# Optimization experiments

Measured on AMD Instinct MI355X. Metric: run time of the kernel, lower is better.

## Reference

```python
"""One inference step of a chunk-causal hybrid streaming encoder (YOCO-style dual path).

Trunk (DEPTH layers, each a single pre-RMSNorm mixer sub-layer with residual add):
  layers 0..N_A_LAYERS-1 : Griffin/Hawk recurrent block. Combined input projection -> [x branch | SiLU gate],
                           width-4 causal depthwise conv, RG-LRU scan, gate multiply, output projection.
  shared K/V             : computed ONCE from the residual stream after the last A layer (own RMSNorm gain,
                           one K/V projection, per-head RMS key norm); every B layer reads it.
  layers N_A_LAYERS..    : sliding-window GQA with learned per-head sinks (gpt-oss style), QK-norm, NoPE.
                           Input projection -> [queries | SiLU gate], output projection. Window 128 rounded
                           to whole chunks: a frame in chunk c reads chunks c-2, c-1, c (banded blocks).

Inputs:
  x_prompt    (BATCH, SEQ, D_MODEL)           first SEQ frames of BATCH new streams (positions 0..SEQ-1)
  x_sample    (DEC_BATCH, DEC_SEQ, D_MODEL)   next frames of DEC_BATCH running streams (positions PAST_LEN..)
  state_conv  (N_A_LAYERS, DEC_BATCH, CONV_W-1, D_RNN)  last 3 conv-input rows per A layer
  state_rglru (N_A_LAYERS, DEC_BATCH, D_RNN)            RG-LRU hidden state per A layer
  cache_k_win (DEC_BATCH, WINDOW, N_KV, HEAD_DIM)       shared (key-normed) K rows of the last WINDOW frames
  cache_v_win (DEC_BATCH, WINDOW, N_KV, HEAD_DIM)       shared V rows of the last WINDOW frames
  followed by the weights.

Output tuple:
  (y_prompt    (BATCH, SEQ, D_MODEL),
   y_sample    (DEC_BATCH, DEC_SEQ, D_MODEL),
   conv_prompt (N_A_LAYERS, BATCH, CONV_W-1, D_RNN),
   h_prompt    (N_A_LAYERS, BATCH, D_RNN),
   k_prompt    (BATCH, WINDOW, N_KV, HEAD_DIM),
   v_prompt    (BATCH, WINDOW, N_KV, HEAD_DIM),
   conv_sample (N_A_LAYERS, DEC_BATCH, CONV_W-1, D_RNN),
   h_sample    (N_A_LAYERS, DEC_BATCH, D_RNN),
   k_sample    (DEC_BATCH, WINDOW, N_KV, HEAD_DIM),
   v_sample    (DEC_BATCH, WINDOW, N_KV, HEAD_DIM))
"""
import jax, jax.numpy as jnp
from jax import lax

D_MODEL = 1024
BATCH = 16
SEQ = 2048
DEPTH = 2
DEC_BATCH = 32
DEC_SEQ = 64

CHUNK = 64
N_A_LAYERS = DEPTH // 2
N_B_LAYERS = DEPTH - N_A_LAYERS
D_RNN = D_MODEL
GATE_BLOCK = 256
N_GATE_BLOCKS = D_RNN // GATE_BLOCK
CONV_W = 4
LRU_C = 8.0
HEAD_DIM = 64
N_HEADS = D_MODEL // HEAD_DIM
N_KV = 2
GROUP = N_HEADS // N_KV
WINDOW = 128
WIN_CHUNKS = WINDOW // CHUNK
EPS = 1e-6
NEG = -1e30


def _rmsnorm(x, g):
    xf = x.astype(jnp.float32)
    y = xf * lax.rsqrt(jnp.mean(xf * xf, axis=-1, keepdims=True) + EPS)
    return (y * g.astype(jnp.float32)).astype(x.dtype)


def _causal_conv(u, buf, w, b):
    t = u.shape[1]
    up = jnp.concatenate([buf.astype(u.dtype), u], axis=1)
    out = b
    for j in range(CONV_W):
        out = out + w[j] * up[:, j:j + t]
    return out, up[:, -(CONV_W - 1):]


def _block_diag(u, w, b):
    bsz, t, _ = u.shape
    ub = u.reshape(bsz, t, N_GATE_BLOCKS, GATE_BLOCK)
    return jnp.einsum('btnc,ncd->btnd', ub, w).reshape(bsz, t, D_RNN) + b


def _rglru(u, h0, w_gx, b_gx, w_ga, b_ga, lam):
    uf = u.astype(jnp.float32)
    i_t = jax.nn.sigmoid(_block_diag(u, w_gx, b_gx).astype(jnp.float32))
    r_t = jax.nn.sigmoid(_block_diag(u, w_ga, b_ga).astype(jnp.float32))
    log_a = LRU_C * r_t * jax.nn.log_sigmoid(lam.astype(jnp.float32))
    a = jnp.exp(log_a)
    mult = jnp.sqrt(-jnp.expm1(2.0 * log_a))
    bx = mult * i_t * uf
    bx = bx.at[:, 0].add(a[:, 0] * h0.astype(jnp.float32))

    def combine(l, r):
        return (l[0] * r[0], r[0] * l[1] + r[1])

    _, h = lax.associative_scan(combine, (a, bx), axis=1)
    return h, h[:, -1]


def _layer_a(x, conv_buf, h0, norm_g, w_in, cw, cb, w_gx, b_gx, w_ga, b_ga, lam, w_out):
    u = _rmsnorm(x, norm_g) @ w_in
    xb, gate = jnp.split(u, 2, axis=-1)
    xc, new_buf = _causal_conv(xb, conv_buf, cw, cb)
    h, h_last = _rglru(xc, h0, w_gx, b_gx, w_ga, b_ga, lam)
    y = (h * jax.nn.silu(gate.astype(jnp.float32))).astype(x.dtype) @ w_out
    return x + y, new_buf.astype(conv_buf.dtype), h_last.astype(h0.dtype)


def _shared_kv(x, norm_g, w_kv, k_norm):
    bsz, t, _ = x.shape
    kv = _rmsnorm(x, norm_g) @ w_kv
    k, v = jnp.split(kv, 2, axis=-1)
    k = _rmsnorm(k.reshape(bsz, t, N_KV, HEAD_DIM), k_norm)
    v = v.reshape(bsz, t, N_KV, HEAD_DIM)
    return k, v


def _sink_attention(q, k, v, sink, valid):
    s = jnp.einsum('bnqhgd,bnkhd->bnhgqk', q.astype(jnp.float32), k.astype(jnp.float32))
    s = s * (HEAD_DIM ** -0.5)
    s = jnp.where(valid[None, :, None, None, None, :], s, NEG)
    sk = sink.astype(jnp.float32).reshape(1, 1, N_KV, GROUP, 1, 1)
    m = jnp.maximum(jnp.max(s, axis=-1, keepdims=True), sk)
    p = jnp.exp(s - m)
    denom = jnp.sum(p, axis=-1, keepdims=True) + jnp.exp(sk - m)
    return jnp.einsum('bnhgqk,bnkhd->bnqhgd', p / denom, v.astype(jnp.float32))


def _band_attend(q, k, v, sink):
    bsz, s = q.shape[:2]
    nc = s // CHUNK
    qc = q.reshape(bsz, nc, CHUNK, N_KV, GROUP, HEAD_DIM)
    pad = ((0, 0), (WINDOW, 0), (0, 0), (0, 0))
    kp = jnp.pad(k, pad).reshape(bsz, nc + WIN_CHUNKS, CHUNK, N_KV, HEAD_DIM)
    vp = jnp.pad(v, pad).reshape(bsz, nc + WIN_CHUNKS, CHUNK, N_KV, HEAD_DIM)
    kb = jnp.concatenate([kp[:, j:j + nc] for j in range(WIN_CHUNKS + 1)], axis=2)
    vb = jnp.concatenate([vp[:, j:j + nc] for j in range(WIN_CHUNKS + 1)], axis=2)
    key_pos = (jnp.arange(nc)[:, None] * CHUNK
               + jnp.arange((WIN_CHUNKS + 1) * CHUNK)[None, :] - WINDOW)
    o = _sink_attention(qc, kb, vb, sink, key_pos >= 0)
    return o.reshape(bsz, s, N_HEADS * HEAD_DIM)


def _step_attend(q, k_all, v_all, sink):
    bsz, t = q.shape[:2]
    qc = q.reshape(bsz, 1, t, N_KV, GROUP, HEAD_DIM)
    valid = jnp.ones((1, k_all.shape[1]), dtype=bool)
    o = _sink_attention(qc, k_all[:, None], v_all[:, None], sink, valid)
    return o.reshape(bsz, t, N_HEADS * HEAD_DIM)


def _layer_b(x, k_att, v_att, is_prompt, norm_g, w_in, q_norm, sink, w_out):
    bsz, t, _ = x.shape
    u = _rmsnorm(x, norm_g) @ w_in
    q, gate = jnp.split(u, 2, axis=-1)
    q = _rmsnorm(q.reshape(bsz, t, N_HEADS, HEAD_DIM), q_norm)
    if is_prompt:
        o = _band_attend(q, k_att, v_att, sink)
    else:
        o = _step_attend(q, k_att, v_att, sink)
    y = (o * jax.nn.silu(gate.astype(jnp.float32))).astype(x.dtype) @ w_out
    return x + y


def _trunk(x, conv_state, h_state, k_cache, v_cache, is_prompt, params):
    (norm_a, w_in_a, conv_w, conv_b, w_gate_x, b_gate_x, w_gate_a, b_gate_a, lru_lambda,
     w_out_a, norm_kv, w_kv, k_norm, norm_b, w_in_b, q_norm, sinks, w_out_b) = params
    new_conv, new_h = [], []
    k_att = v_att = k_buf = v_buf = None
    for layer in range(DEPTH):
        if layer < N_A_LAYERS:
            i = layer
            x, cbuf, hl = _layer_a(x, conv_state[i], h_state[i], norm_a[i], w_in_a[i], conv_w[i],
                                   conv_b[i], w_gate_x[i], b_gate_x[i], w_gate_a[i], b_gate_a[i],
                                   lru_lambda[i], w_out_a[i])
            new_conv.append(cbuf)
            new_h.append(hl)
        else:
            if layer == N_A_LAYERS:
                k_new, v_new = _shared_kv(x, norm_kv, w_kv, k_norm)
                if is_prompt:
                    k_att, v_att = k_new, v_new
                else:
                    k_att = jnp.concatenate([k_cache.astype(k_new.dtype), k_new], axis=1)
                    v_att = jnp.concatenate([v_cache.astype(v_new.dtype), v_new], axis=1)
                k_buf, v_buf = k_att[:, -WINDOW:], v_att[:, -WINDOW:]
            j = layer - N_A_LAYERS
            x = _layer_b(x, k_att, v_att, is_prompt, norm_b[j], w_in_b[j], q_norm[j], sinks[j],
                         w_out_b[j])
    return x, jnp.stack(new_conv), jnp.stack(new_h), k_buf, v_buf


def setup_inputs(seed: int = 0) -> dict:
    key = jax.random.key(seed)
    ks = jax.random.split(key, 32)
    f32 = jnp.float32
    nrm = lambda k, shape, scale: jax.random.normal(k, shape, f32) * scale
    u = jax.random.uniform(ks[14], (N_A_LAYERS, D_RNN), f32, 0.9, 0.999)
    return {
        "x_prompt": nrm(ks[0], (BATCH, SEQ, D_MODEL), 1.0),
        "x_sample": nrm(ks[1], (DEC_BATCH, DEC_SEQ, D_MODEL), 1.0),
        "state_conv": nrm(ks[2], (N_A_LAYERS, DEC_BATCH, CONV_W - 1, D_RNN), 1.0),
        "state_rglru": nrm(ks[3], (N_A_LAYERS, DEC_BATCH, D_RNN), 0.5),
        "cache_k_win": nrm(ks[4], (DEC_BATCH, WINDOW, N_KV, HEAD_DIM), 1.0),
        "cache_v_win": nrm(ks[5], (DEC_BATCH, WINDOW, N_KV, HEAD_DIM), 1.0),
        "norm_a": 1.0 + nrm(ks[6], (N_A_LAYERS, D_MODEL), 0.02),
        "w_in_a": nrm(ks[7], (N_A_LAYERS, D_MODEL, 2 * D_RNN), D_MODEL ** -0.5),
        "conv_w": nrm(ks[8], (N_A_LAYERS, CONV_W, D_RNN), CONV_W ** -0.5),
        "conv_b": nrm(ks[9], (N_A_LAYERS, D_RNN), 0.02),
        "w_gate_x": nrm(ks[10], (N_A_LAYERS, N_GATE_BLOCKS, GATE_BLOCK, GATE_BLOCK), GATE_BLOCK ** -0.5),
        "b_gate_x": nrm(ks[11], (N_A_LAYERS, D_RNN), 0.02),
        "w_gate_a": nrm(ks[12], (N_A_LAYERS, N_GATE_BLOCKS, GATE_BLOCK, GATE_BLOCK), GATE_BLOCK ** -0.5),
        "b_gate_a": nrm(ks[13], (N_A_LAYERS, D_RNN), 0.02),
        "lru_lambda": jnp.log(u) - jnp.log1p(-u),
        "w_out_a": nrm(ks[15], (N_A_LAYERS, D_RNN, D_MODEL), D_RNN ** -0.5),
        "norm_kv": 1.0 + nrm(ks[16], (D_MODEL,), 0.02),
        "w_kv": nrm(ks[17], (D_MODEL, 2 * N_KV * HEAD_DIM), D_MODEL ** -0.5),
        "k_norm": 1.0 + nrm(ks[18], (HEAD_DIM,), 0.02),
        "norm_b": 1.0 + nrm(ks[19], (N_B_LAYERS, D_MODEL), 0.02),
        "w_in_b": nrm(ks[20], (N_B_LAYERS, D_MODEL, 2 * N_HEADS * HEAD_DIM), D_MODEL ** -0.5),
        "q_norm": 1.0 + nrm(ks[21], (N_B_LAYERS, HEAD_DIM), 0.02),
        "sinks": nrm(ks[22], (N_B_LAYERS, N_HEADS), 0.5),
        "w_out_b": nrm(ks[23], (N_B_LAYERS, N_HEADS * HEAD_DIM, D_MODEL), (N_HEADS * HEAD_DIM) ** -0.5),
    }


def reference(x_prompt, x_sample, state_conv, state_rglru, cache_k_win, cache_v_win,
              norm_a, w_in_a, conv_w, conv_b, w_gate_x, b_gate_x, w_gate_a, b_gate_a, lru_lambda,
              w_out_a, norm_kv, w_kv, k_norm, norm_b, w_in_b, q_norm, sinks, w_out_b):
    params = (norm_a, w_in_a, conv_w, conv_b, w_gate_x, b_gate_x, w_gate_a, b_gate_a, lru_lambda,
              w_out_a, norm_kv, w_kv, k_norm, norm_b, w_in_b, q_norm, sinks, w_out_b)
    bp = x_prompt.shape[0]
    conv0 = jnp.zeros((N_A_LAYERS, bp, CONV_W - 1, D_RNN), x_prompt.dtype)
    h0 = jnp.zeros((N_A_LAYERS, bp, D_RNN), x_prompt.dtype)
    y_prompt, conv_p, h_p, k_p, v_p = _trunk(x_prompt, conv0, h0, None, None, True, params)
    y_sample, conv_s, h_s, k_s, v_s = _trunk(x_sample, state_conv, state_rglru, cache_k_win,
                                             cache_v_win, False, params)
    return (y_prompt, y_sample, conv_p, h_p, k_p, v_p, conv_s, h_s, k_s, v_s)
```

## Files before the change

kernel.hip:

```cpp
#include <hip/hip_runtime.h>
#include <hip/hip_cooperative_groups.h>
#include <cstdio>
#include <cstdint>
namespace cg = cooperative_groups;

#ifndef MK_SINGLE
#define MK_SINGLE 1
#endif
#ifndef PROBE_MASK
#define PROBE_MASK 0
#endif
#define REPS(k) (((PROBE_MASK >> (k)) & 1) ? 3 : 1)

namespace pg8 {
#define PG8_LAS __attribute__((address_space(3)))
typedef unsigned short bf16_t;
typedef short bf16x8 __attribute__((ext_vector_type(8)));
typedef float f32x4 __attribute__((ext_vector_type(4)));
typedef unsigned u32x4 __attribute__((ext_vector_type(4)));
constexpr int BM = 256, BK = 64, HALF = 128, HTB = HALF * BK * 2  , STAGE_BYTES = 8 * HTB, NXCD = 8, WGM = 8;

__host__ __device__ __forceinline__ int lds_byte(int r, int c) { const int st = (r >> 4) * 2 + (c >> 5), rr = r & 15, cc = c & 31, ob = rr * 64 + cc * 2; return st * 1024 + (ob ^ (((ob >> 9) & 1) << 5)); }
__host__ __device__ __forceinline__ void stage_rc(int b, int& R, int& C) { const int st = b / 1024, sb = b % 1024, swz = sb ^ (((sb >> 9) & 1) << 5); R = (st >> 1) * 16 + swz / 64; C = (st & 1) * 32 + (swz % 64) / 2; }
__host__ __device__ __forceinline__ int perm32(int rho) { const int n = rho >> 4, i = rho & 15; return 8 * (i >> 2) + 4 * n + (i & 3); }

struct Unit { int pm, pn; };
struct Gemm { const bf16_t* A; const bf16_t* Bt; int M, N, K, lda, ldb, apn_shift, apn_elems; };

struct StaticOrder {
    int nM, nN, nwg, G, c;
    __host__ __device__ void init(int M, int N, int G_, int c_) { nM = M / BM; nN = N / BM; nwg = nM * nN; G = G_; c = c_; }
    __host__ __device__ bool next(int i, Unit& u) const {
        const long L = (long)i * G + c; if (L >= nwg) return false;
        int wgid = (int)L; { const int q = nwg / NXCD, r = nwg % NXCD, xcd = wgid % NXCD, off = wgid / NXCD; wgid = (xcd < r ? xcd * (q + 1) : r * (q + 1) + (xcd - r) * q) + off; }
        const int nig = WGM * nN, gid = wgid / nig, fm = gid * WGM, gsz = (nM - fm) < WGM ? (nM - fm) : WGM;
        u.pm = fm + ((wgid % nig) % gsz); u.pn = (wgid % nig) / gsz; return true;
    }
};

__device__ __forceinline__ unsigned cvt_pk_bf16(float lo, float hi) { unsigned r; asm volatile("v_cvt_pk_bf16_f32 %0, %1, %2" : "=v"(r) : "v"(lo), "v"(hi)); return r; }

template <class Epi, class Sched, bool ALIGN_EPI>
__device__ __forceinline__ void gemm_phase(PG8_LAS unsigned char* lds, const Gemm g, const Sched& S, const Epi& E) {
    const int tid = threadIdx.x, wid = __builtin_amdgcn_readfirstlane(tid >> 6), lane = tid & 63, wr = wid >> 2, wc = wid & 3, fr = lane & 15, fq = lane >> 4;
    const int K = g.K, nt = K / BK;
    unsigned voffA[2], voffB[2];
#pragma unroll
    for (int i = 0; i < 2; ++i) { int R, C; stage_rc(tid * 16 + i * 8192, R, C); const int Rb = Epi::PERM ? ((R & ~31) + perm32(R & 31)) : R;
        voffA[i] = (unsigned)(R * g.lda + C) * 2u; voffB[i] = (unsigned)(Rb * g.ldb + C) * 2u; }
    const size_t kstep = (size_t)(BK * 2);
    const size_t hstepA = (size_t)HALF * g.lda * 2, hstepB = (size_t)HALF * g.ldb * 2;
    const size_t tstepA = 2 * hstepA, tstepB = 2 * hstepB;
    const unsigned ldsw = (unsigned)wid * 1024u;
    const int aoff = lds_byte(wr * 64 + fr, fq * 8), boff = lds_byte(wc * 32 + fr, fq * 8);
#define PG8_SA(b, h) (((b) * 2 + (h)) * HTB)
#define PG8_SB(b, h) ((4 + (b) * 2 + (h)) * HTB)
#define PG8_STAGE(bufoff, gbase, voff) do { _Pragma("unroll") for (int _i = 0; _i < 2; ++_i) \
        __builtin_amdgcn_global_load_lds((const unsigned*)((const char*)(gbase) + (voff)[_i]), (PG8_LAS unsigned*)(lds + (bufoff) + ldsw + _i * 8192), 16, 0, 0); } while (0)
#define PG8_LDA(dst, b, h) do { _Pragma("unroll") for (int m = 0; m < 4; ++m) _Pragma("unroll") for (int k = 0; k < 2; ++k) dst[m][k] = *(const PG8_LAS bf16x8*)(lds + PG8_SA(b, h) + aoff + m * 2048 + k * 1024); } while (0)
#define PG8_LDB(dst, b, h) do { _Pragma("unroll") for (int n = 0; n < 2; ++n) _Pragma("unroll") for (int k = 0; k < 2; ++k) dst[n][k] = *(const PG8_LAS bf16x8*)(lds + PG8_SB(b, h) + boff + n * 2048 + k * 1024); } while (0)
#define PG8_MMA(ai, bj, At, Bt) do { __builtin_amdgcn_s_setprio(1); _Pragma("unroll") for (int m = 0; m < 4; ++m) _Pragma("unroll") for (int n = 0; n < 2; ++n) _Pragma("unroll") for (int k = 0; k < 2; ++k) \
        acc[ai][bj][m][n] = __builtin_amdgcn_mfma_f32_16x16x32_bf16(Bt[n][k], At[m][k], acc[ai][bj][m][n], 0, 0, 0); __builtin_amdgcn_s_setprio(0); } while (0)
#define PG8_WAIT_V(n) asm volatile("s_waitcnt vmcnt(" #n ")" ::: "memory")
#define PG8_WAIT_L(n) asm volatile("s_waitcnt lgkmcnt(" #n ")" ::: "memory")
#define PG8_BAR __builtin_amdgcn_s_barrier()
#define PG8_SCHED __builtin_amdgcn_sched_barrier(0)
#define PG8_AOFF(u) ((size_t)(((u).pn >> g.apn_shift) * g.apn_elems) * 2)
    Unit cur, nxt; int ui = 0;
    if (!S.next(0, cur)) return;
    f32x4 acc[2][2][4][2];
#pragma unroll
    for (int a = 0; a < 2; ++a)
#pragma unroll
        for (int b = 0; b < 2; ++b)
#pragma unroll
            for (int m = 0; m < 4; ++m)
#pragma unroll
                for (int n = 0; n < 2; ++n) acc[a][b][m][n] = (f32x4){0.f, 0.f, 0.f, 0.f};
    bf16x8 At[4][2], B0[2][2], B1[2][2];
    const char* cA = (const char*)g.A + (size_t)cur.pm * tstepA + PG8_AOFF(cur); const char* cB = (const char*)g.Bt + (size_t)cur.pn * tstepB;
    PG8_STAGE(PG8_SB(0, 0), cB, voffB); PG8_STAGE(PG8_SB(0, 1), cB + hstepB, voffB); PG8_STAGE(PG8_SA(0, 0), cA, voffA); PG8_STAGE(PG8_SA(0, 1), cA + hstepA, voffA);
    if (wr == 1) PG8_BAR;
// ... 67 lines not shown
constexpr int LDS_BYTES = 135168;
constexpr int NPH = 10;

__device__ __forceinline__ unsigned pk2(float lo, float hi) { return pg8::cvt_pk_bf16(lo, hi); }
__device__ __forceinline__ float bflo(unsigned w) { return __uint_as_float(w << 16); }
__device__ __forceinline__ float bfhi(unsigned w) { return __uint_as_float(w & 0xffff0000u); }
__device__ __forceinline__ float bf2f(bf16_t b) { return __uint_as_float((unsigned)b << 16); }
__device__ __forceinline__ float sigmoidf_(float x) { return __builtin_amdgcn_rcpf(1.0f + __expf(-x)); }
__device__ __forceinline__ float wave_sum(float v) {
#pragma unroll
    for (int o = 1; o < 64; o <<= 1) v += __shfl_xor(v, o);
    return v;
}

using pg8::Unit;
struct EpiStore {
    static constexpr bool PERM = true;
    bf16_t* O; int ldc;
    __device__ __forceinline__ void operator()(const f32x4 (&acc)[2][2][4][2], const Unit& u, int wr, int wc, int fr_, int fq_) const {
        int fr = fr_, fq = fq_; asm volatile("" : "+v"(fr), "+v"(fq));
        const int row0 = u.pm * 256 + wr * 64 + fr, col0 = u.pn * 256 + wc * 32 + 8 * fq;
#pragma unroll
        for (int ai = 0; ai < 2; ++ai)
#pragma unroll
            for (int m = 0; m < 4; ++m) { bf16_t* rowp = O + (size_t)(row0 + ai * 128 + m * 16) * ldc + col0;
#pragma unroll
                for (int bj = 0; bj < 2; ++bj) { const f32x4 v0 = acc[ai][bj][m][0], v1 = acc[ai][bj][m][1];
                    v4u w; w.x = pk2(v0[0], v0[1]); w.y = pk2(v0[2], v0[3]); w.z = pk2(v1[0], v1[1]); w.w = pk2(v1[2], v1[3]);
                    *(v4u*)(rowp + bj * 128) = w; } }
    }
};
struct EpiGate {
    static constexpr bool PERM = true;
    const bf16_t* XC; const float* bgx; const float* bga; const float* lam; unsigned* AB;
    __device__ __forceinline__ void operator()(const f32x4 (&acc)[2][2][4][2], const Unit& u, int wr, int wc, int fr_, int fq_) const {
        int fr = fr_, fq = fq_; asm volatile("" : "+v"(fr), "+v"(fq));
        const int row0 = u.pm * 256 + wr * 64 + fr, ch0 = u.pn * 128 + wc * 32 + 8 * fq;
#pragma unroll
        for (int ai = 0; ai < 2; ++ai)
#pragma unroll
            for (int m = 0; m < 4; ++m) { const size_t off = (size_t)(row0 + ai * 128 + m * 16) * D + ch0;
                asm volatile("" ::: "memory");
                const v4u xw = *(const v4u*)(XC + off);
                float xc[8] = {bflo(xw.x), bfhi(xw.x), bflo(xw.y), bfhi(xw.y), bflo(xw.z), bfhi(xw.z), bflo(xw.w), bfhi(xw.w)};
#pragma unroll
                for (int n = 0; n < 2; ++n) { const f32x4 t0 = *(const f32x4*)(bgx + ch0 + 4 * n), t1 = *(const f32x4*)(bga + ch0 + 4 * n), t2 = *(const f32x4*)(lam + ch0 + 4 * n);
                    unsigned ow[4];
#pragma unroll
                    for (int e = 0; e < 4; ++e) {
                        const float ig = sigmoidf_(acc[ai][0][m][n][e] + t0[e]);
                        const float rg = sigmoidf_(acc[ai][1][m][n][e] + t1[e]);
                        const float la = t2[e] * rg;
                        const float a = __expf(la);
                        const float mult = sqrtf(fmaxf(1.0f - a * a, 0.f));
                        const float bxv = mult * ig * xc[4 * n + e];
                        const _Float16 lh = (_Float16)la;
                        ow[e] = (unsigned)__builtin_bit_cast(unsigned short, lh) | (pk2(bxv, bxv) & 0xffff0000u); }
                    *(v4u*)(AB + off + 4 * n) = (v4u){ow[0], ow[1], ow[2], ow[3]};
                    __builtin_amdgcn_sched_barrier(0); } }
    }
};
struct EpiOutA {
    static constexpr bool PERM = true;
    const float* xp; const float* xs; float* X1; bf16_t* X1B; float* SS;
    __device__ __forceinline__ void operator()(const f32x4 (&acc)[2][2][4][2], const Unit& u, int wr, int wc, int fr_, int fq_) const {
        int fr = fr_, fq = fq_; asm volatile("" : "+v"(fr), "+v"(fq));
        const int row0 = u.pm * 256 + wr * 64 + fr, col0 = u.pn * 256 + wc * 32 + 8 * fq;
#pragma unroll
        for (int ai = 0; ai < 2; ++ai)
#pragma unroll
            for (int m = 0; m < 4; ++m) { const int row = row0 + ai * 128 + m * 16;
                asm volatile("" ::: "memory");
                const float* xr = (row < MP) ? xp + (size_t)row * D : xs + (size_t)(row - MP) * D;
                float ssq = 0.f;
#pragma unroll
                for (int bj = 0; bj < 2; ++bj) { const int c = col0 + bj * 128;
                    const f32x4 v0 = acc[ai][bj][m][0] + *(const f32x4*)(xr + c), v1 = acc[ai][bj][m][1] + *(const f32x4*)(xr + c + 4);
                    *(f32x4*)(X1 + (size_t)row * D + c) = v0; *(f32x4*)(X1 + (size_t)row * D + c + 4) = v1;
                    v4u w; w.x = pk2(v0[0], v0[1]); w.y = pk2(v0[2], v0[3]); w.z = pk2(v1[0], v1[1]); w.w = pk2(v1[2], v1[3]);
                    *(v4u*)(X1B + (size_t)row * D + c) = w;
                    ssq += (v0[0] * v0[0] + v0[1] * v0[1]) + (v0[2] * v0[2] + v0[3] * v0[3]) + (v1[0] * v1[0] + v1[1] * v1[1]) + (v1[2] * v1[2] + v1[3] * v1[3]); }
                ssq += __shfl_xor(ssq, 16); ssq += __shfl_xor(ssq, 32);
                if (fq == 0) atomicAdd(SS + row, ssq); }
    }
};
struct EpiB {
    static constexpr bool PERM = true;
    const float* SS; const float* qg; const float* kg; bf16_t* QB; bf16_t* GB; bf16_t* KB; bf16_t* VTP; bf16_t* VTS; float* out;
    __device__ __forceinline__ void operator()(const f32x4 (&acc)[2][2][4][2], const Unit& u, int wr, int wc, int fr_, int fq_) const {
        int fr = fr_, fq = fq_; asm volatile("" : "+v"(fr), "+v"(fq));
        const int Hd = 4 * u.pn + wc, row0 = u.pm * 256 + wr * 64 + fr;
        const bool normed = (Hd < 16) || (Hd == 32) || (Hd == 33);
        const float* gsrc = (Hd < 16) ? qg : kg; const float gscale = (Hd < 16) ? 0.125f : 1.0f;
#pragma unroll
        for (int ai = 0; ai < 2; ++ai)
#pragma unroll
            for (int m = 0; m < 4; ++m) { const int row = row0 + ai * 128 + m * 16;
                asm volatile("" ::: "memory");
                const float rs = rsqrtf(SS[row] * (1.0f / D) + EPS);
                float v[2][8];
#pragma unroll
                for (int bj = 0; bj < 2; ++bj)
#pragma unroll
                    for (int n = 0; n < 2; ++n)
#pragma unroll
                        for (int e = 0; e < 4; ++e) v[bj][4 * n + e] = acc[ai][bj][m][n][e] * rs;
                if (normed) {
                    float ssq = 0.f;
#pragma unroll
                    for (int bj = 0; bj < 2; ++bj)
#pragma unroll
// ... 15 lines not shown
                    bf16_t* dst = ((Hd < 16) ? QB : GB) + (size_t)row * D + (Hd & 15) * 64 + 8 * fq;
#pragma unroll
                    for (int bj = 0; bj < 2; ++bj) { v4u w; w.x = pk2(v[bj][0], v[bj][1]); w.y = pk2(v[bj][2], v[bj][3]); w.z = pk2(v[bj][4], v[bj][5]); w.w = pk2(v[bj][6], v[bj][7]);
                        *(v4u*)(dst + 32 * bj) = w; }
                } else {
                    const int h = Hd & 1; const bool isv = Hd >= 34;
                    float* od = nullptr; int sq, t;
                    if (row < MP) { sq = row >> 11; t = row & 2047; if (t >= TP - 128) od = out + (isv ? O_VP : O_KP) + ((size_t)(sq * 128 + (t - (TP - 128))) * 2 + h) * 64; }
                    else { sq = (row - MP) >> 6; t = (row - MP) & 63; od = out + (isv ? O_VS : O_KS) + ((size_t)(sq * 128 + 64 + t) * 2 + h) * 64; }
                    if (od) {
#pragma unroll
                        for (int bj = 0; bj < 2; ++bj) { float* p = od + 32 * bj + 8 * fq;
                            *(f32x4*)p = (f32x4){v[bj][0], v[bj][1], v[bj][2], v[bj][3]}; *(f32x4*)(p + 4) = (f32x4){v[bj][4], v[bj][5], v[bj][6], v[bj][7]}; }
                    }
                    if (!isv) {
                        bf16_t* dst = KB + (size_t)row * 128 + h * 64 + 8 * fq;
#pragma unroll
                        for (int bj = 0; bj < 2; ++bj) { v4u w; w.x = pk2(v[bj][0], v[bj][1]); w.y = pk2(v[bj][2], v[bj][3]); w.z = pk2(v[bj][4], v[bj][5]); w.w = pk2(v[bj][6], v[bj][7]);
                            *(v4u*)(dst + 32 * bj) = w; }
                    } else {
                        bf16_t* vb; int pitch;
                        if (row < MP) { vb = VTP + (size_t)((sq * 2 + h) * 64) * TP + t; pitch = TP; } else { vb = VTS + (size_t)((sq * 2 + h) * 64) * TS + t; pitch = TS; }
#pragma unroll
                        for (int bj = 0; bj < 2; ++bj)
#pragma unroll
                            for (int e = 0; e < 8; ++e) vb[(size_t)(32 * bj + 8 * fq + e) * pitch] = (bf16_t)(pk2(v[bj][e], v[bj][e]) & 0xffffu);
                    }
                }
            }
    }
};
struct EpiOutB {
    static constexpr bool PERM = true;
    float* Y;
    __device__ __forceinline__ void operator()(const f32x4 (&acc)[2][2][4][2], const Unit& u, int wr, int wc, int fr_, int fq_) const {
        int fr = fr_, fq = fq_; asm volatile("" : "+v"(fr), "+v"(fq));
        const int row0 = u.pm * 256 + wr * 64 + fr, col0 = u.pn * 256 + wc * 32 + 8 * fq;
#pragma unroll
        for (int ai = 0; ai < 2; ++ai)
#pragma unroll
            for (int m = 0; m < 4; ++m) { float* yr = Y + (size_t)(row0 + ai * 128 + m * 16) * D + col0;
                asm volatile("" ::: "memory");
#pragma unroll
                for (int bj = 0; bj < 2; ++bj) { float* p = yr + bj * 128;
                    const f32x4 v0 = acc[ai][bj][m][0] + *(const f32x4*)p, v1 = acc[ai][bj][m][1] + *(const f32x4*)(p + 4);
                    *(f32x4*)p = v0; *(f32x4*)(p + 4) = v1; } }
    }
};

struct RmId { __device__ __forceinline__ int operator()(int n) const { return n; } };
struct RmGate { int g, isA; __device__ __forceinline__ int operator()(int n) const { return 256 * (2 * g + (n >> 7)) + (n & 127) + (isA ? 128 : 0); } };
struct RmHead { int head0; __device__ __forceinline__ int operator()(int n) const { const int H = head0 + (n >> 6), j = n & 63; return 256 * (H >> 2) + 128 * (j >> 5) + 32 * (H & 3) + (j & 31); } };
template <class RM>
__device__ __forceinline__ void transpose_item(const float* W, int ldw, int nblk, const float* gain, bf16_t* WT, int ldt, const RM rm, LAS float* scr, int item, int lane) {
    const int kb = item / nblk, nb = item % nblk, k0 = 64 * kb, n0 = 32 * nb;
#pragma unroll 8
    for (int i = 0; i < 32; ++i) { const int kk = 2 * i + (lane >> 5); const float gsc = gain ? gain[k0 + kk] : 1.0f; scr[kk * 33 + (lane & 31)] = W[(size_t)(k0 + kk) * ldw + n0 + (lane & 31)] * gsc; }
    asm volatile("s_waitcnt lgkmcnt(0)" ::: "memory");
    const int c = lane & 7;
#pragma unroll
    for (int j = 0; j < 4; ++j) { const int n = (lane >> 3) + 8 * j; const LAS float* s = scr + (8 * c) * 33 + n;
        v4u o; o.x = pk2(s[0 * 33], s[1 * 33]); o.y = pk2(s[2 * 33], s[3 * 33]); o.z = pk2(s[4 * 33], s[5 * 33]); o.w = pk2(s[6 * 33], s[7 * 33]);
        *(v4u*)(WT + (size_t)rm(n0 + n) * ldt + k0 + 8 * c) = o; }
    asm volatile("s_waitcnt lgkmcnt(0)" ::: "memory");
}


#define XB_TMO      128
#define XB_XCNT(j)  (256  + 64 * (j))
#define XB_XSUB(j)  (1280 + 64 * (j))
#define XB_XGEN(j)  (2304 + 64 * (j))
#define XB_TOP      3328
#define XB_TOPGEN   3392
#define XCD_BAR_WORDS 3456
#define XB_SPIN_CAP (1u << 22)
__device__ __forceinline__ unsigned xb_ld(unsigned* p)              { return __hip_atomic_load(p, __ATOMIC_RELAXED, __HIP_MEMORY_SCOPE_AGENT); }
__device__ __forceinline__ unsigned xb_add(unsigned* p, unsigned v) { return __hip_atomic_fetch_add(p, v, __ATOMIC_RELAXED, __HIP_MEMORY_SCOPE_AGENT); }
__device__ __forceinline__ unsigned xb_xcc_id() { return (unsigned)__builtin_amdgcn_s_getreg((3 << 11) | 20) & 0xFu; }
// ... 50 lines not shown
struct Args { const float* in[24]; float* out; unsigned char* ws; int ph_lo, ph_hi; };

__global__ void __launch_bounds__(512, 2) yoco_fwd(Args args) {
    extern __shared__ __attribute__((aligned(16))) unsigned char lds_raw[];
    LAS unsigned char* lds = (LAS unsigned char*)lds_raw;
    const int tid = threadIdx.x, lane = tid & 63, wave = __builtin_amdgcn_readfirstlane(tid >> 6);
    const int G = gridDim.x, bid = blockIdx.x;
    const int gw = bid * 8 + wave, NGW = G * 8;
    const int gtid = bid * 512 + tid, NT = G * 512;
    unsigned char* ws = args.ws; float* out = args.out;
typedef const float* cfp_t;
#define ARGP(k) (((cfp_t const volatile __attribute__((address_space(4)))*)__builtin_amdgcn_kernarg_segment_ptr())[k])
    bf16_t* WT_INA = (bf16_t*)(ws + WS_WINA); bf16_t* WT_GATE = (bf16_t*)(ws + WS_WGATE); bf16_t* WT_OUTA = (bf16_t*)(ws + WS_WOUTA);
    bf16_t* WT_B = (bf16_t*)(ws + WS_WB); bf16_t* WT_OUTB = (bf16_t*)(ws + WS_WOUTB);
    float* SS = (float*)(ws + WS_SS); float* CL = (float*)(ws + WS_SS + 512 * 1024); float* CP = (float*)(ws + WS_CP); float* CH = (float*)(ws + WS_CH);
    bf16_t* KC = (bf16_t*)(ws + WS_KC); bf16_t* VTC = (bf16_t*)(ws + WS_VTC); bf16_t* VTS = (bf16_t*)(ws + WS_VTS);
    bf16_t* KB = (bf16_t*)(ws + WS_KB); bf16_t* VTP = (bf16_t*)(ws + WS_VTP);
    bf16_t* XN = (bf16_t*)(ws + WS_R1); bf16_t* XC = XN; bf16_t* HG = XN;
    bf16_t* U = (bf16_t*)(ws + WS_R2); bf16_t* X1B = U;
    unsigned* AB = (unsigned*)(ws + WS_R3); bf16_t* QB = (bf16_t*)(ws + WS_R3); bf16_t* GB = QB + (size_t)M * D;
    const int lo = args.ph_lo, hi = args.ph_hi;
#ifdef ONLYPH
#define IN(k) ((k) == ONLYPH && lo <= (k) && (k) < hi)
#else
#define IN(k) (lo <= (k) && (k) < hi)
#endif
#if MK_SINGLE
    volatile LAS unsigned* MISC = (volatile LAS unsigned*)(lds + 131072);
    if (tid < 64) MISC[tid] = 0u;
    __syncthreads();
    const XcdBarrier bar = xcd_barrier_post((unsigned*)ws, MISC + 8);
    cg::this_grid().sync();
#define SEAM(k) do { if (IN(k) && IN((k) + 1)) xcd_barrier(bar); } while (0)
#else
#define SEAM(k) do { } while (0)
#endif

    if (IN(0)) for (int rep_ = 0; rep_ < REPS(0); ++rep_) {
        const float* xp = ARGP(0); const float* xs = ARGP(1); const float* cache_k = ARGP(4); const float* cache_v = ARGP(5); const float* norm_a = ARGP(6); const float* w_in_a = ARGP(7);
        const float* w_gx = ARGP(10); const float* w_ga = ARGP(12); const float* lam = ARGP(14); const float* w_out_a = ARGP(15); const float* norm_kv = ARGP(16); const float* w_kv = ARGP(17);
        const float* norm_b = ARGP(19); const float* w_in_b = ARGP(20); const float* w_out_b = ARGP(23);
        LAS float* scr = (LAS float*)(lds + wave * 16384);
        constexpr int NITEMS = 1024 + 256 + 512 + 1024 + 128 + 512;
        for (int it = gw; it < NITEMS; it += NGW) {
            int r = it;
            if (r < 1024) { transpose_item(w_in_a, 2048, 64, norm_a, WT_INA, 1024, RmId{}, scr, r, lane); continue; } r -= 1024;
            if (r < 256) { const int gm = r >> 5, gi = gm & 3, isA = gm >> 2; transpose_item((isA ? w_ga : w_gx) + (size_t)gi * 65536, 256, 8, nullptr, WT_GATE, 256, RmGate{gi, isA}, scr, r & 31, lane); continue; } r -= 256;
            if (r < 512) { transpose_item(w_out_a, 1024, 32, nullptr, WT_OUTA, 1024, RmId{}, scr, r, lane); continue; } r -= 512;
            if (r < 1024) { transpose_item(w_in_b, 2048, 64, norm_b, WT_B, 1024, RmHead{0}, scr, r, lane); continue; } r -= 1024;
            if (r < 128) { transpose_item(w_kv, 256, 8, norm_kv, WT_B, 1024, RmHead{32}, scr, r, lane); continue; } r -= 128;
            transpose_item(w_out_b, 1024, 32, nullptr, WT_OUTB, 1024, RmId{}, scr, r, lane);
        }
        for (int m = 2 * gw; m < M; m += 2 * NGW) {
            const float* xrow0 = (m < MP) ? xp + (size_t)m * D : xs + (size_t)(m - MP) * D;
            const f32x4* xr0 = (const f32x4*)xrow0 + lane; const f32x4* xr1 = xr0 + 256;
            f32x4 v[4], w[4]; float s0 = 0.f, s1 = 0.f;
#pragma unroll
            for (int j = 0; j < 4; ++j) { v[j] = xr0[64 * j]; w[j] = xr1[64 * j]; }
#pragma unroll
            for (int j = 0; j < 4; ++j) { s0 += (v[j].x * v[j].x + v[j].y * v[j].y) + (v[j].z * v[j].z + v[j].w * v[j].w); s1 += (w[j].x * w[j].x + w[j].y * w[j].y) + (w[j].z * w[j].z + w[j].w * w[j].w); }
            const float rs0 = rsqrtf(wave_sum(s0) * (1.0f / D) + EPS), rs1 = rsqrtf(wave_sum(s1) * (1.0f / D) + EPS);
            v2u* o0 = (v2u*)(XN + (size_t)m * D) + lane; v2u* o1 = o0 + 256;
#pragma unroll
            for (int j = 0; j < 4; ++j) { o0[64 * j] = (v2u){pk2(v[j].x * rs0, v[j].y * rs0), pk2(v[j].z * rs0, v[j].w * rs0)}; o1[64 * j] = (v2u){pk2(w[j].x * rs1, w[j].y * rs1), pk2(w[j].z * rs1, w[j].w * rs1)}; }
        }
        for (int i = gtid; i < M; i += NT) SS[i] = 0.f;
        for (int i = gtid; i < D; i += NT) { const float l = lam[i]; CL[i] = 8.0f * (fminf(l, 0.f) - log1pf(__expf(-fabsf(l)))); }
        for (int i = gtid; i < NBS * 128 * 128; i += NT) { KC[i] = (bf16_t)(pk2(cache_k[i], 0.f) & 0xffffu);
// ... 25 lines not shown
            for (int e = 0; e < 8; ++e) { bb[e] = conv_b[c0 + e];
#pragma unroll
                for (int j = 0; j < 4; ++j) w[j][e] = conv_w[j * D + c0 + e]; }
#pragma unroll
            for (int j = 0; j < 3; ++j) {
                if (t0 == 0) {
#pragma unroll
                    for (int e = 0; e < 8; ++e) xh[j][e] = st ? st[j * D + c0 + e] : 0.f;
                } else {
                    const v4u q = *(const v4u*)(U + (size_t)(row0 - 3 + j) * 2048 + c0);
                    xh[j][0] = bflo(q.x); xh[j][1] = bfhi(q.x); xh[j][2] = bflo(q.y); xh[j][3] = bfhi(q.y); xh[j][4] = bflo(q.z); xh[j][5] = bfhi(q.z); xh[j][6] = bflo(q.w); xh[j][7] = bfhi(q.w);
                }
            }
#pragma unroll
            for (int r = 0; r < 16; ++r) {
                const v4u q = *(const v4u*)(U + (size_t)(row0 + r) * 2048 + c0);
                float x3[8] = {bflo(q.x), bfhi(q.x), bflo(q.y), bfhi(q.y), bflo(q.z), bfhi(q.z), bflo(q.w), bfhi(q.w)};
                float o[8];
#pragma unroll
                for (int e = 0; e < 8; ++e) o[e] = bb[e] + w[0][e] * xh[0][e] + w[1][e] * xh[1][e] + w[2][e] * xh[2][e] + w[3][e] * x3[e];
                *(v4u*)(XC + (size_t)(row0 + r) * D + c0) = (v4u){pk2(o[0], o[1]), pk2(o[2], o[3]), pk2(o[4], o[5]), pk2(o[6], o[7])};
                if (t0 + r >= T - 3) { float* p = cso + (size_t)(t0 + r - (T - 3)) * D + c0;
                    *(f32x4*)p = (f32x4){x3[0], x3[1], x3[2], x3[3]}; *(f32x4*)(p + 4) = (f32x4){x3[4], x3[5], x3[6], x3[7]}; }
#pragma unroll
                for (int e = 0; e < 8; ++e) { xh[0][e] = xh[1][e]; xh[1][e] = xh[2][e]; xh[2][e] = x3[e]; }
            }
        }
        __syncthreads();
    }
    SEAM(2);

    if (IN(3)) for (int rep_ = 0; rep_ < REPS(3); ++rep_) {
        pg8::Gemm g{XC, WT_GATE, M, 2048, 256, 1024, 256, 1, 256}; pg8::StaticOrder S; S.init(M, 2048, G, bid);
        EpiGate E{XC, ARGP(11), ARGP(13), CL, AB};
        pg8::gemm_phase<EpiGate, pg8::StaticOrder, true>(lds, g, S, E);
    }
    SEAM(3);

    if (IN(4)) for (int rep_ = 0; rep_ < REPS(4); ++rep_) {
        for (int it = gw; it < (M / 64) * 16; it += NGW) {
            const int uid = it >> 4, c = (it & 15) * 64 + lane;
            const unsigned* p = AB + (size_t)uid * 64 * D + c;
            float P = 1.f, H = 0.f;
#pragma unroll 1
            for (int r0 = 0; r0 < 64; r0 += 32) {
                unsigned wv[32];
#pragma unroll
                for (int i = 0; i < 32; ++i) wv[i] = p[(size_t)(r0 + i) * D];
#pragma unroll
                for (int i = 0; i < 32; ++i) { const float la = (float)__builtin_bit_cast(_Float16, (unsigned short)(wv[i] & 0xffffu)); const float a = __expf(la);
                    P *= a; H = a * H + bfhi(wv[i]); }
            }
            CP[(size_t)uid * D + c] = P; CH[(size_t)uid * D + c] = H;
        }
        __syncthreads();
    }
    SEAM(4);

    if (IN(5)) for (int rep_ = 0; rep_ < REPS(5); ++rep_) {
        const float* state_h = ARGP(3);
        for (int it = gw; it < (M / 64) * 16; it += NGW) {
            const int uid = it >> 4, c = (it & 15) * 64 + lane;
            int k; float h;
            if (uid < 512) { k = uid & 31; h = 0.f; } else { k = 0; h = state_h[(size_t)(uid - 512) * D + c]; }
            {
                const float* cp0 = CP + (size_t)(uid - k) * D + c; const float* ch0 = CH + (size_t)(uid - k) * D + c;
#pragma unroll 1
                for (int j0 = 0; j0 < k; j0 += 16) {
                    float pa[16], pb[16];
#pragma unroll
                    for (int i = 0; i < 16; ++i) { const bool ok = (j0 + i) < k; pa[i] = ok ? cp0[(size_t)(j0 + i) * D] : 1.0f; pb[i] = ok ? ch0[(size_t)(j0 + i) * D] : 0.0f; }
#pragma unroll
                    for (int i = 0; i < 16; ++i) h = pa[i] * h + pb[i];
                }
            }
            const unsigned* p = AB + (size_t)uid * 64 * D + c;
            const bf16_t* gp = U + (size_t)uid * 64 * 2048 + 1024 + c;
            bf16_t* hp = HG + (size_t)uid * 64 * D + c;
#pragma unroll 1
            for (int r0 = 0; r0 < 64; r0 += 32) {
                unsigned wv[32]; bf16_t gv[32];
#pragma unroll
                for (int i = 0; i < 32; ++i) { wv[i] = p[(size_t)(r0 + i) * D]; gv[i] = gp[(size_t)(r0 + i) * 2048]; }
#pragma unroll
                for (int i = 0; i < 32; ++i) { const float la = (float)__builtin_bit_cast(_Float16, (unsigned short)(wv[i] & 0xffffu)); const float a = __expf(la);
                    h = a * h + bfhi(wv[i]); const float gt = bf2f(gv[i]); const float hg = h * gt * sigmoidf_(gt);
                    hp[(size_t)(r0 + i) * D] = (bf16_t)(pk2(hg, hg) & 0xffffu); }
            }
            if (uid >= 512) out[O_HS + (size_t)(uid - 512) * D + c] = h;
            else if (k == 31) out[O_HP + (size_t)(uid >> 5) * D + c] = h;
        }
        __syncthreads();
    }
    SEAM(5);

    if (IN(6)) for (int rep_ = 0; rep_ < REPS(6); ++rep_) {
        pg8::Gemm g{HG, WT_OUTA, M, 1024, 1024, 1024, 1024, 0, 0}; pg8::StaticOrder S; S.init(M, 1024, G, bid);
        EpiOutA E{ARGP(0), ARGP(1), out + O_Y, X1B, SS};
        pg8::gemm_phase<EpiOutA, pg8::StaticOrder, true>(lds, g, S, E);
    }
    SEAM(6);

    if (IN(7)) for (int rep_ = 0; rep_ < REPS(7); ++rep_) {
        pg8::Gemm g{X1B, WT_B, M, 2304, 1024, 1024, 1024, 0, 0}; pg8::StaticOrder S; S.init(M, 2304, G, bid);
        EpiB E{SS, ARGP(21), ARGP(18), QB, GB, KB, VTP, VTS, out};
        pg8::gemm_phase<EpiB, pg8::StaticOrder, true>(lds, g, S, E);
    }
    SEAM(7);

    if (IN(8)) for (int rep_ = 0; rep_ < REPS(8); ++rep_) {
        const float* sinks = ARGP(22);
        const int i16 = lane & 15, g4 = lane >> 4;
        constexpr int KP = 144, VP = 400, KBYTES = 192 * KP, BUFB = KBYTES + 64 * VP;
        const int rl = tid >> 3, c8 = tid & 7;
        const int kk_s = 32 * (rl >> 5) + 8 * ((rl & 15) >> 2) + (rl & 3) + 4 * ((rl >> 4) & 1);
        const int ksrc = kk_s * 128 + 8 * c8, kdst = rl * KP + 16 * c8, vdst = KBYTES + rl * VP + 16 * c8;
        int row0, kvh; const bf16_t* kp[3]; const bf16_t* vp[3]; int vpitch[3]; bool valid[3];
        v4u kreg[3], vreg[3]; bf16x8 qn[4][2];
#define ATT_DESC(u_) do { if ((u_) < 1024) { const int s_ = (u_) >> 6, c_ = ((u_) >> 1) & 31; kvh = (u_) & 1; row0 = s_ * TP + 64 * c_; \
            _Pragma("unroll") for (int jb = 0; jb < 3; ++jb) { const int cc = c_ - 2 + jb; valid[jb] = cc >= 0; const int ccc = cc < 0 ? 0 : cc; \
                kp[jb] = KB + (size_t)(s_ * TP + 64 * ccc) * 128 + kvh * 64; vp[jb] = VTP + (size_t)((s_ * 2 + kvh) * 64) * TP + 64 * ccc; vpitch[jb] = TP; } \
        } else { const int u2 = (u_) - 1024, b_ = u2 >> 1; kvh = u2 & 1; row0 = MP + 64 * b_; \
            _Pragma("unroll") for (int jb = 0; jb < 2; ++jb) { valid[jb] = true; kp[jb] = KC + (size_t)(b_ * 128 + 64 * jb) * 128 + kvh * 64; vp[jb] = VTC + (size_t)((b_ * 2 + kvh) * 64) * 128 + 64 * jb; vpitch[jb] = 128; } \
            valid[2] = true; kp[2] = KB + (size_t)(MP + 64 * b_) * 128 + kvh * 64; vp[2] = VTS + (size_t)((b_ * 2 + kvh) * 64) * TS; vpitch[2] = TS; } } while (0)
#define ATT_LOAD() do { _Pragma("unroll") for (int jb = 0; jb < 3; ++jb) if (valid[jb]) { kreg[jb] = *(const v4u*)(kp[jb] + ksrc); vreg[jb] = *(const v4u*)(vp[jb] + (size_t)rl * vpitch[jb] + 8 * c8); } \
            _Pragma("unroll") for (int qt = 0; qt < 4; ++qt) { const size_t qoff = (size_t)(row0 + 16 * qt + i16) * D + (kvh * 8 + wave) * 64 + 8 * g4; \
                qn[qt][0] = *(const bf16x8*)(QB + qoff); qn[qt][1] = *(const bf16x8*)(QB + qoff + 32); } } while (0)
        int u = bid, buf = 0;
        if (u < 1088) { ATT_DESC(u); ATT_LOAD(); }
        for (; u < 1088; u += G) {
            LAS unsigned char* L = lds + buf * BUFB;
// ... 44 lines not shown
                const float inv = 1.0f / (sum + __expf(sk - mx));
                bf16x8 pf[6];
#pragma unroll
                for (int kb = 0; kb < 6; ++kb) { const f32x4 p0 = s[2 * kb] * inv, p1 = s[2 * kb + 1] * inv;
                    const v4u w = (v4u){pk2(p0[0], p0[1]), pk2(p0[2], p0[3]), pk2(p1[0], p1[1]), pk2(p1[2], p1[3])};
                    pf[kb] = __builtin_bit_cast(bf16x8, w); }
#pragma unroll
                for (int dt = 0; dt < 4; ++dt) {
                    f32x4 oc = (f32x4){0.f, 0.f, 0.f, 0.f};
#pragma unroll
                    for (int jb = 0; jb < 3; ++jb) {
                        const bool ok = (jb == 0) ? v0 : ((jb == 1) ? v1 : true);
                        if (ok) {
#pragma unroll
                            for (int sb = 0; sb < 2; ++sb) {
                                const bf16x8 vf = *(const LAS bf16x8*)(L + KBYTES + (16 * dt + i16) * VP + (64 * jb + 32 * sb + 8 * g4) * 2);
                                oc = __builtin_amdgcn_mfma_f32_16x16x32_bf16(vf, pf[2 * jb + sb], oc, 0, 0, 0); }
                        }
                    }
                    *(v2u*)(HG + ooff + 16 * dt) = (v2u){pk2(oc[0] * bflo(gw2[dt].x), oc[1] * bfhi(gw2[dt].x)), pk2(oc[2] * bflo(gw2[dt].y), oc[3] * bfhi(gw2[dt].y))};
                }
                __builtin_amdgcn_sched_barrier(0);
            }
            buf ^= 1;
        }
#undef ATT_DESC
#undef ATT_LOAD
        __syncthreads();
    }
    SEAM(8);

    if (IN(9)) for (int rep_ = 0; rep_ < REPS(9); ++rep_) {
        pg8::Gemm g{HG, WT_OUTB, M, 1024, 1024, 1024, 1024, 0, 0}; pg8::StaticOrder S; S.init(M, 1024, G, bid);
        EpiOutB E{out + O_Y};
        pg8::gemm_phase<EpiOutB, pg8::StaticOrder, true>(lds, g, S, E);
    }
#undef IN
#undef SEAM
}

extern "C" void kernel_launch(void* const* d_in, const int* in_sizes, int n_in, void* d_out, int out_size, void* d_ws, size_t ws_size, hipStream_t stream) {
    static int grid = 0;
    if (grid == 0) {
        if (n_in != 24 || ws_size < WS_END) { fprintf(stderr, "kernel_launch: unexpected n_in %d / ws %zu\n", n_in, ws_size); grid = -1; return; }
        int dev = 0, cus = 0, per_cu = 0;
        (void)hipGetDevice(&dev);
        (void)hipDeviceGetAttribute(&cus, hipDeviceAttributeMultiprocessorCount, dev);
        if (hipFuncSetAttribute((const void*)yoco_fwd, hipFuncAttributeMaxDynamicSharedMemorySize, LDS_BYTES) != hipSuccess) { fprintf(stderr, "kernel_launch: hipFuncSetAttribute failed\n"); }
        if (hipOccupancyMaxActiveBlocksPerMultiprocessor(&per_cu, (const void*)yoco_fwd, 512, LDS_BYTES) != hipSuccess || per_cu < 1) { fprintf(stderr, "kernel_launch: occupancy query gave %d\n", per_cu); per_cu = 1; }
        (void)hipGetLastError();
        if (per_cu > 1) per_cu = 1;
        grid = cus * per_cu;
    }
    if (grid < 0) return;
    Args a{};
    for (int i = 0; i < 24; ++i) a.in[i] = (const float*)d_in[i];
    a.out = (float*)d_out; a.ws = (unsigned char*)d_ws;
#if MK_SINGLE
    if (hipMemsetAsync(d_ws, 0, 16384, stream) != hipSuccess) { fprintf(stderr, "kernel_launch: memset of the barrier words failed\n"); return; }
    a.ph_lo = 0; a.ph_hi = NPH;
    void* kargs[] = {&a};
    hipError_t e = hipLaunchCooperativeKernel((const void*)yoco_fwd, dim3(grid), dim3(512), kargs, LDS_BYTES, stream);
    if (e != hipSuccess) fprintf(stderr, "cooperative launch failed: %s (grid %d)\n", hipGetErrorString(e), grid);
#else
    for (int ph = 0; ph < NPH; ++ph) {
        a.ph_lo = ph; a.ph_hi = ph + 1;
        hipLaunchKernelGGL(yoco_fwd, dim3(grid), dim3(512), LDS_BYTES, stream, a);
// ... 4 lines not shown
```

Measured before the change: 1.048 ms.

## Fuse RG-LRU chunk summaries into gate GEMM epilogue and drop fp32 residual

Permutes the A-operand row order in the gate GEMM so each lane holds 4 consecutive time rows, then computes per-64-row chunk products and partial hidden states in the epilogue with a shuffle-based associative scan. This removes the separate chunk-summary phase, which re-read the AB buffer, along with one grid barrier. Separately, the fp32 residual X1 store is dropped and the final epilogue rebuilds the residual from the bf16 X1B copy. That saves write and read bandwidth but rounds the residual to bf16, adding precision error in y.

```diff
diff --git a/kernel.hip b/kernel.hip
--- a/kernel.hip
+++ b/kernel.hip
@@ -40,14 +40,15 @@
 
 __device__ __forceinline__ unsigned cvt_pk_bf16(float lo, float hi) { unsigned r; asm volatile("v_cvt_pk_bf16_f32 %0, %1, %2" : "=v"(r) : "v"(lo), "v"(hi)); return r; }
 
-template <class Epi, class Sched, bool ALIGN_EPI>
+template <class Epi, class Sched, bool ALIGN_EPI, bool ROWPERM = false>
 __device__ __forceinline__ void gemm_phase(PG8_LAS unsigned char* lds, const Gemm g, const Sched& S, const Epi& E) {
     const int tid = threadIdx.x, wid = __builtin_amdgcn_readfirstlane(tid >> 6), lane = tid & 63, wr = wid >> 2, wc = wid & 3, fr = lane & 15, fq = lane >> 4;
     const int K = g.K, nt = K / BK;
     unsigned voffA[2], voffB[2];
 #pragma unroll
     for (int i = 0; i < 2; ++i) { int R, C; stage_rc(tid * 16 + i * 8192, R, C); const int Rb = Epi::PERM ? ((R & ~31) + perm32(R & 31)) : R;
-        voffA[i] = (unsigned)(R * g.lda + C) * 2u; voffB[i] = (unsigned)(Rb * g.ldb + C) * 2u; }
+        const int Ra = ROWPERM ? ((R & 64) + 4 * (R & 15) + ((R >> 4) & 3)) : R;
+        voffA[i] = (unsigned)(Ra * g.lda + C) * 2u; voffB[i] = (unsigned)(Rb * g.ldb + C) * 2u; }
     const size_t kstep = (size_t)(BK * 2);
     const size_t hstepA = (size_t)HALF * g.lda * 2, hstepB = (size_t)HALF * g.ldb * 2;
     const size_t tstepA = 2 * hstepA, tstepB = 2 * hstepB;
@@ -181,14 +182,16 @@
 };
 struct EpiGate {
     static constexpr bool PERM = true;
-    const bf16_t* XC; const float* bgx; const float* bga; const float* lam; unsigned* AB;
+    const bf16_t* XC; const float* bgx; const float* bga; const float* lam; unsigned* AB; float* CP; float* CH;
     __device__ __forceinline__ void operator()(const f32x4 (&acc)[2][2][4][2], const Unit& u, int wr, int wc, int fr_, int fq_) const {
         int fr = fr_, fq = fq_; asm volatile("" : "+v"(fr), "+v"(fq));
-        const int row0 = u.pm * 256 + wr * 64 + fr, ch0 = u.pn * 128 + wc * 32 + 8 * fq;
-#pragma unroll
-        for (int ai = 0; ai < 2; ++ai)
-#pragma unroll
-            for (int m = 0; m < 4; ++m) { const size_t off = (size_t)(row0 + ai * 128 + m * 16) * D + ch0;
+        const int ch0 = u.pn * 128 + wc * 32 + 8 * fq;
+#pragma unroll
+        for (int ai = 0; ai < 2; ++ai) {
+            const int rbase = u.pm * 256 + ai * 128 + wr * 64;
+            float PA[8], PB[8];
+#pragma unroll
+            for (int m = 0; m < 4; ++m) { const size_t off = (size_t)(rbase + 4 * fr + m) * D + ch0;
                 asm volatile("" ::: "memory");
                 const v4u xw = *(const v4u*)(XC + off);
                 float xc[8] = {bflo(xw.x), bfhi(xw.x), bflo(xw.y), bfhi(xw.y), bflo(xw.z), bfhi(xw.z), bflo(xw.w), bfhi(xw.w)};
@@ -204,14 +207,26 @@
                         const float mult = sqrtf(fmaxf(1.0f - a * a, 0.f));
                         const float bxv = mult * ig * xc[4 * n + e];
                         const _Float16 lh = (_Float16)la;
-                        ow[e] = (unsigned)__builtin_bit_cast(unsigned short, lh) | (pk2(bxv, bxv) & 0xffff0000u); }
+                        const unsigned bw = pk2(bxv, bxv) & 0xffff0000u;
+                        ow[e] = (unsigned)__builtin_bit_cast(unsigned short, lh) | bw;
+                        const float ar = __expf((float)lh), br = __uint_as_float(bw);
+                        if (m == 0) { PA[4 * n + e] = ar; PB[4 * n + e] = br; } else { PA[4 * n + e] *= ar; PB[4 * n + e] = ar * PB[4 * n + e] + br; } }
                     *(v4u*)(AB + off + 4 * n) = (v4u){ow[0], ow[1], ow[2], ow[3]};
                     __builtin_amdgcn_sched_barrier(0); } }
+#pragma unroll
+            for (int sft = 1; sft < 16; sft <<= 1) { const bool hi = (fr & sft) != 0;
+#pragma unroll
+                for (int j = 0; j < 8; ++j) { const float pa = __shfl_xor(PA[j], sft), pb = __shfl_xor(PB[j], sft);
+                    PB[j] = hi ? (PA[j] * pb + PB[j]) : (pa * PB[j] + pb); PA[j] *= pa; } }
+            if (fr == 0) { const size_t co = (size_t)(rbase >> 6) * D + ch0;
+                *(f32x4*)(CP + co) = (f32x4){PA[0], PA[1], PA[2], PA[3]}; *(f32x4*)(CP + co + 4) = (f32x4){PA[4], PA[5], PA[6], PA[7]};
+                *(f32x4*)(CH + co) = (f32x4){PB[0], PB[1], PB[2], PB[3]}; *(f32x4*)(CH + co + 4) = (f32x4){PB[4], PB[5], PB[6], PB[7]}; }
+        }
     }
 };
 struct EpiOutA {
     static constexpr bool PERM = true;
-    const float* xp; const float* xs; float* X1; bf16_t* X1B; float* SS;
+    const float* xp; const float* xs; bf16_t* X1B; float* SS;
     __device__ __forceinline__ void operator()(const f32x4 (&acc)[2][2][4][2], const Unit& u, int wr, int wc, int fr_, int fq_) const {
         int fr = fr_, fq = fq_; asm volatile("" : "+v"(fr), "+v"(fq));
         const int row0 = u.pm * 256 + wr * 64 + fr, col0 = u.pn * 256 + wc * 32 + 8 * fq;
@@ -225,7 +240,6 @@
 #pragma unroll
                 for (int bj = 0; bj < 2; ++bj) { const int c = col0 + bj * 128;
                     const f32x4 v0 = acc[ai][bj][m][0] + *(const f32x4*)(xr + c), v1 = acc[ai][bj][m][1] + *(const f32x4*)(xr + c + 4);
-                    *(f32x4*)(X1 + (size_t)row * D + c) = v0; *(f32x4*)(X1 + (size_t)row * D + c + 4) = v1;
                     v4u w; w.x = pk2(v0[0], v0[1]); w.y = pk2(v0[2], v0[3]); w.z = pk2(v1[0], v1[1]); w.w = pk2(v1[2], v1[3]);
                     *(v4u*)(X1B + (size_t)row * D + c) = w;
                     ssq += (v0[0] * v0[0] + v0[1] * v0[1]) + (v0[2] * v0[2] + v0[3] * v0[3]) + (v1[0] * v1[0] + v1[1] * v1[1]) + (v1[2] * v1[2] + v1[3] * v1[3]); }
@@ -307,18 +321,18 @@
 };
 struct EpiOutB {
     static constexpr bool PERM = true;
-    float* Y;
+    const bf16_t* X1B; float* Y;
     __device__ __forceinline__ void operator()(const f32x4 (&acc)[2][2][4][2], const Unit& u, int wr, int wc, int fr_, int fq_) const {
         int fr = fr_, fq = fq_; asm volatile("" : "+v"(fr), "+v"(fq));
         const int row0 = u.pm * 256 + wr * 64 + fr, col0 = u.pn * 256 + wc * 32 + 8 * fq;
 #pragma unroll
         for (int ai = 0; ai < 2; ++ai)
 #pragma unroll
-            for (int m = 0; m < 4; ++m) { float* yr = Y + (size_t)(row0 + ai * 128 + m * 16) * D + col0;
+            for (int m = 0; m < 4; ++m) { const size_t ro = (size_t)(row0 + ai * 128 + m * 16) * D + col0;
                 asm volatile("" ::: "memory");
 #pragma unroll
-                for (int bj = 0; bj < 2; ++bj) { float* p = yr + bj * 128;
-                    const f32x4 v0 = acc[ai][bj][m][0] + *(const f32x4*)p, v1 = acc[ai][bj][m][1] + *(const f32x4*)(p + 4);
+                for (int bj = 0; bj < 2; ++bj) { const v4u xw = *(const v4u*)(X1B + ro + bj * 128); float* p = Y + ro + bj * 128;
+                    const f32x4 v0 = acc[ai][bj][m][0] + (f32x4){bflo(xw.x), bfhi(xw.x), bflo(xw.y), bfhi(xw.y)}, v1 = acc[ai][bj][m][1] + (f32x4){bflo(xw.z), bfhi(xw.z), bflo(xw.w), bfhi(xw.w)};
                     *(f32x4*)p = v0; *(f32x4*)(p + 4) = v1; } }
     }
 };
@@ -435,8 +449,10 @@
     const XcdBarrier bar = xcd_barrier_post((unsigned*)ws, MISC + 8);
     cg::this_grid().sync();
 #define SEAM(k) do { if (IN(k) && IN((k) + 1)) xcd_barrier(bar); } while (0)
+#define SEAM_BAR() xcd_barrier(bar)
 #else
 #define SEAM(k) do { } while (0)
+#define SEAM_BAR() do { } while (0)
 #endif
 
     if (IN(0)) for (int rep_ = 0; rep_ < REPS(0); ++rep_) {
@@ -528,30 +544,11 @@
 
     if (IN(3)) for (int rep_ = 0; rep_ < REPS(3); ++rep_) {
         pg8::Gemm g{XC, WT_GATE, M, 2048, 256, 1024, 256, 1, 256}; pg8::StaticOrder S; S.init(M, 2048, G, bid);
-        EpiGate E{XC, ARGP(11), ARGP(13), CL, AB};
-        pg8::gemm_phase<EpiGate, pg8::StaticOrder, true>(lds, g, S, E);
-    }
-    SEAM(3);
-
-    if (IN(4)) for (int rep_ = 0; rep_ < REPS(4); ++rep_) {
-        for (int it = gw; it < (M / 64) * 16; it += NGW) {
-            const int uid = it >> 4, c = (it & 15) * 64 + lane;
-            const unsigned* p = AB + (size_t)uid * 64 * D + c;
-            float P = 1.f, H = 0.f;
-#pragma unroll 1
-            for (int r0 = 0; r0 < 64; r0 += 32) {
-                unsigned wv[32];
-#pragma unroll
-                for (int i = 0; i < 32; ++i) wv[i] = p[(size_t)(r0 + i) * D];
-#pragma unroll
-                for (int i = 0; i < 32; ++i) { const float la = (float)__builtin_bit_cast(_Float16, (unsigned short)(wv[i] & 0xffffu)); const float a = __expf(la);
-                    P *= a; H = a * H + bfhi(wv[i]); }
-            }
-            CP[(size_t)uid * D + c] = P; CH[(size_t)uid * D + c] = H;
-        }
-        __syncthreads();
-    }
-    SEAM(4);
+        EpiGate E{XC, ARGP(11), ARGP(13), CL, AB, CP, CH};
+        pg8::gemm_phase<EpiGate, pg8::StaticOrder, true, true>(lds, g, S, E);
+    }
+    if (IN(3) && IN(5)) { SEAM_BAR(); }
+
 
     if (IN(5)) for (int rep_ = 0; rep_ < REPS(5); ++rep_) {
         const float* state_h = ARGP(3);
@@ -592,7 +589,7 @@
 
     if (IN(6)) for (int rep_ = 0; rep_ < REPS(6); ++rep_) {
         pg8::Gemm g{HG, WT_OUTA, M, 1024, 1024, 1024, 1024, 0, 0}; pg8::StaticOrder S; S.init(M, 1024, G, bid);
-        EpiOutA E{ARGP(0), ARGP(1), out + O_Y, X1B, SS};
+        EpiOutA E{ARGP(0), ARGP(1), X1B, SS};
         pg8::gemm_phase<EpiOutA, pg8::StaticOrder, true>(lds, g, S, E);
     }
     SEAM(6);
@@ -703,7 +700,7 @@
 
     if (IN(9)) for (int rep_ = 0; rep_ < REPS(9); ++rep_) {
         pg8::Gemm g{HG, WT_OUTB, M, 1024, 1024, 1024, 1024, 0, 0}; pg8::StaticOrder S; S.init(M, 1024, G, bid);
-        EpiOutB E{out + O_Y};
+        EpiOutB E{X1B, out + O_Y};
         pg8::gemm_phase<EpiOutB, pg8::StaticOrder, true>(lds, g, S, E);
     }
 #undef IN
```

New measurement: 983.4 us. 1.07x faster.
